# Performance work log

Measured on AMD Instinct MI355X. Metric: run time of the kernel, lower is better.

Reference implementation:

```python
"""Two-layer interleaved hybrid decoder trunk (causal).

Layer 0: macaron half-step SwiGLU -> Griffin recurrent block (RG-LRU) -> macaron half-step SwiGLU.
Layer 1: macaron half-step SwiGLU -> LongNet-style mixture of dilated sliding-window attentions
         (QK-norm, shared T5 relative-position bias, groups merged by softmax denominators) -> half-step SwiGLU.
Input  x: (BATCH, SEQ, D_MODEL) float32.  Output: (BATCH, SEQ, D_MODEL).
"""
import math
import jax, jax.numpy as jnp
from jax import lax

D_MODEL = 1024
BATCH = 8
SEQ = 2048
DEPTH = 2

N_MIXERS = 2
N_A_LAYERS = (DEPTH + 1) // 2
N_B_LAYERS = DEPTH // 2
RMS_EPS = 1e-6

D_FF = 2816
FFN_RES = 0.5

D_RNN = 1280
N_RNN_BLOCKS = 10
RNN_BLOCK = D_RNN // N_RNN_BLOCKS
CONV_WIDTH = 4
LRU_C = 8.0

HEAD_DIM = 64
HEADS_PER_GROUP = D_MODEL // HEAD_DIM
DILATION_GROUPS = ((128, 1), (512, 4), (2048, 16))
N_GROUPS = len(DILATION_GROUPS)
N_ATT_HEADS = N_GROUPS * HEADS_PER_GROUP
QKV_WIDTH = 3 * N_ATT_HEADS * HEAD_DIM
ATT_OUT_WIDTH = HEADS_PER_GROUP * HEAD_DIM
N_BUCKETS = 32
MAX_DISTANCE = 2048


def rms_norm(x, g):
    xf = x.astype(jnp.float32)
    y = xf * lax.rsqrt(jnp.mean(xf * xf, axis=-1, keepdims=True) + RMS_EPS)
    return (y * g.astype(jnp.float32)).astype(x.dtype)


def swiglu(x, w_in, w_out):
    gate, up = jnp.split(x @ w_in, 2, axis=-1)
    return (jax.nn.silu(gate) * up) @ w_out


def rglru_mixer(x, w_in, conv_w, conv_b, w_a, b_a, w_x, b_x, lam, w_out):
    B, S, _ = x.shape
    gate, u = jnp.split(x @ w_in, 2, axis=-1)
    up = jnp.pad(u, ((0, 0), (CONV_WIDTH - 1, 0), (0, 0)))
    conv = conv_b
    for k in range(CONV_WIDTH):
        conv = conv + up[:, k:k + S] * conv_w[k]
    uf = conv.astype(jnp.float32)
    ub = uf.reshape(B, S, N_RNN_BLOCKS, RNN_BLOCK)
    r = jax.nn.sigmoid(jnp.einsum('bsnc,ncd->bsnd', ub, w_a.astype(jnp.float32)).reshape(B, S, D_RNN) + b_a.astype(jnp.float32))
    i = jax.nn.sigmoid(jnp.einsum('bsnc,ncd->bsnd', ub, w_x.astype(jnp.float32)).reshape(B, S, D_RNN) + b_x.astype(jnp.float32))
    log_a = -LRU_C * r * jax.nn.softplus(-lam.astype(jnp.float32))
    a = jnp.exp(log_a)
    b = jnp.sqrt(-jnp.expm1(2.0 * log_a)) * (i * uf)

    def combine(left, right):
        a1, b1 = left
        a2, b2 = right
        return a1 * a2, a2 * b1 + b2

    _, h = lax.associative_scan(combine, (a, b), axis=1)
    y = h.astype(x.dtype) * jax.nn.gelu(gate)
    return y @ w_out


def t5_causal_bucket(dist):
    max_exact = N_BUCKETS // 2
    n = jnp.maximum(dist, 0)
    nf = jnp.maximum(n, 1).astype(jnp.float32)
    large = max_exact + (jnp.log(nf / max_exact) / math.log(MAX_DISTANCE / max_exact) * (N_BUCKETS - max_exact)).astype(jnp.int32)
    large = jnp.minimum(large, N_BUCKETS - 1)
    return jnp.where(n < max_exact, n, large)


def dilated_group(q, k, v, bias_tbl, window, dilation):
    B, S, H, Dh = q.shape
    d = dilation
    blk = window // dilation
    span = d * blk
    Sp = ((S + span - 1) // span) * span
    pad = ((0, 0), (0, Sp - S), (0, 0), (0, 0))
    L = Sp // d
    nb = L // blk

    def to_sub(t):
        t = jnp.pad(t, pad).reshape(B, L, d, H, Dh).transpose(0, 2, 1, 3, 4)
        return t.reshape(B, d, nb, blk, H, Dh)

    def with_prev(t):
        prev = jnp.pad(t, ((0, 0), (0, 0), (1, 0), (0, 0), (0, 0), (0, 0)))[:, :, :-1]
        return jnp.concatenate([prev, t], axis=3)

    qs = to_sub(q).astype(jnp.float32)
    ks = with_prev(to_sub(k)).astype(jnp.float32)
    vs = with_prev(to_sub(v))
    scores = jnp.einsum('brnqhc,brnkhc->brnhqk', qs, ks) * (HEAD_DIM ** -0.5)

    qi = jnp.arange(blk)[:, None]
    kj = jnp.arange(2 * blk)[None, :]
    dist = qi - kj + blk
    band = (dist >= 0) & (dist <= blk)
    key_exists = (jnp.arange(nb)[:, None, None] > 0) | (kj[None] >= blk)
    mask = (band[None] & key_exists)[:, None]
    bias = bias_tbl.astype(jnp.float32)[t5_causal_bucket(dist * d)].transpose(2, 0, 1)
    scores = jnp.where(mask, scores + bias, -jnp.inf)
    lse = jax.nn.logsumexp(scores, axis=-1)
    p = jnp.exp(scores - lse[..., None])
    o = jnp.einsum('brnhqk,brnkhc->brnqhc', p, vs.astype(jnp.float32))
    o = o.reshape(B, d, L, H, Dh).transpose(0, 2, 1, 3, 4).reshape(B, Sp, H, Dh)[:, :S]
    lse = lse.transpose(0, 1, 2, 4, 3).reshape(B, d, L, H).transpose(0, 2, 1, 3).reshape(B, Sp, H)[:, :S]
    return o, lse


def dilated_attention(x, w_qkv, q_gain, k_gain, rel_bias, w_o):
    B, S, _ = x.shape
    qkv = (x @ w_qkv).reshape(B, S, 3, N_GROUPS, HEADS_PER_GROUP, HEAD_DIM)
    q = rms_norm(qkv[:, :, 0], q_gain)
    k = rms_norm(qkv[:, :, 1], k_gain)
    v = qkv[:, :, 2]
    outs, lses = [], []
    for g, (window, dilation) in enumerate(DILATION_GROUPS):
        tbl = rel_bias[:, g * HEADS_PER_GROUP:(g + 1) * HEADS_PER_GROUP]
        o, lse = dilated_group(q[:, :, g], k[:, :, g], v[:, :, g], tbl, window, dilation)
        outs.append(o)
        lses.append(lse)
    wts = jax.nn.softmax(jnp.stack(lses, axis=0), axis=0)
    o = jnp.einsum('gbsh,gbshc->bshc', wts, jnp.stack(outs, axis=0))
    return o.reshape(B, S, ATT_OUT_WIDTH).astype(x.dtype) @ w_o


def setup_inputs(seed: int = 0) -> dict:
    key = jax.random.key(seed)
    ks = jax.random.split(key, 24)
    nrm = jax.random.normal
    f32 = jnp.float32
    x = nrm(ks[0], (BATCH, SEQ, D_MODEL), f32)
    norm_g = 1.0 + 0.05 * nrm(ks[1], (DEPTH, 3, D_MODEL), f32)
    ffn_w_in = nrm(ks[2], (DEPTH, 2, D_MODEL, 2 * D_FF), f32) * D_MODEL ** -0.5
    ffn_w_out = nrm(ks[3], (DEPTH, 2, D_FF, D_MODEL), f32) * D_FF ** -0.5
    rnn_w_in = nrm(ks[4], (N_A_LAYERS, D_MODEL, 2 * D_RNN), f32) * D_MODEL ** -0.5
    rnn_conv_w = nrm(ks[5], (N_A_LAYERS, CONV_WIDTH, D_RNN), f32) * CONV_WIDTH ** -0.5
    rnn_conv_b = 0.02 * nrm(ks[6], (N_A_LAYERS, D_RNN), f32)
    rnn_w_a = nrm(ks[7], (N_A_LAYERS, N_RNN_BLOCKS, RNN_BLOCK, RNN_BLOCK), f32) * RNN_BLOCK ** -0.5
    rnn_b_a = 0.02 * nrm(ks[8], (N_A_LAYERS, D_RNN), f32)
    rnn_w_x = nrm(ks[9], (N_A_LAYERS, N_RNN_BLOCKS, RNN_BLOCK, RNN_BLOCK), f32) * RNN_BLOCK ** -0.5
    rnn_b_x = 0.02 * nrm(ks[10], (N_A_LAYERS, D_RNN), f32)
    a_c = jax.random.uniform(ks[11], (N_A_LAYERS, D_RNN), f32, 0.9, 0.999)
    a_base = a_c ** (1.0 / LRU_C)
    rnn_lambda = jnp.log(a_base) - jnp.log1p(-a_base)
    rnn_w_out = nrm(ks[12], (N_A_LAYERS, D_RNN, D_MODEL), f32) * D_RNN ** -0.5
    att_w_qkv = nrm(ks[13], (N_B_LAYERS, D_MODEL, QKV_WIDTH), f32) * D_MODEL ** -0.5
    att_q_gain = 1.0 + 0.05 * nrm(ks[14], (N_B_LAYERS, HEAD_DIM), f32)
    att_k_gain = 1.0 + 0.05 * nrm(ks[15], (N_B_LAYERS, HEAD_DIM), f32)
    att_w_o = nrm(ks[16], (N_B_LAYERS, ATT_OUT_WIDTH, D_MODEL), f32) * ATT_OUT_WIDTH ** -0.5
    rel_bias = 0.5 * nrm(ks[17], (N_BUCKETS, N_ATT_HEADS), f32)
    return {'x': x, 'norm_g': norm_g, 'ffn_w_in': ffn_w_in, 'ffn_w_out': ffn_w_out,
            'rnn_w_in': rnn_w_in, 'rnn_conv_w': rnn_conv_w, 'rnn_conv_b': rnn_conv_b,
            'rnn_w_a': rnn_w_a, 'rnn_b_a': rnn_b_a, 'rnn_w_x': rnn_w_x, 'rnn_b_x': rnn_b_x,
            'rnn_lambda': rnn_lambda, 'rnn_w_out': rnn_w_out,
            'att_w_qkv': att_w_qkv, 'att_q_gain': att_q_gain, 'att_k_gain': att_k_gain,
            'att_w_o': att_w_o, 'rel_bias': rel_bias}


def reference(x, norm_g, ffn_w_in, ffn_w_out, rnn_w_in, rnn_conv_w, rnn_conv_b,
              rnn_w_a, rnn_b_a, rnn_w_x, rnn_b_x, rnn_lambda, rnn_w_out,
              att_w_qkv, att_q_gain, att_k_gain, att_w_o, rel_bias):
    for layer in range(DEPTH):
        g = norm_g[layer]
        x = x + FFN_RES * swiglu(rms_norm(x, g[0]), ffn_w_in[layer, 0], ffn_w_out[layer, 0])
        h = rms_norm(x, g[1])
        j = layer // N_MIXERS
        if layer % N_MIXERS == 0:
            x = x + rglru_mixer(h, rnn_w_in[j], rnn_conv_w[j], rnn_conv_b[j], rnn_w_a[j], rnn_b_a[j],
                                rnn_w_x[j], rnn_b_x[j], rnn_lambda[j], rnn_w_out[j])
        else:
            x = x + dilated_attention(h, att_w_qkv[j], att_q_gain[j], att_k_gain[j], rel_bias, att_w_o[j])
        x = x + FFN_RES * swiglu(rms_norm(x, g[2]), ffn_w_in[layer, 1], ffn_w_out[layer, 1])
    return x
```

## Files before the change

kernel.hip:

```cpp
#include <hip/hip_runtime.h>
#include <cstdio>
#include <cstdint>

#ifndef SINGLE_LAUNCH
#define SINGLE_LAUNCH 1
#define DUP_MASK 0u
#define DUP_N 1
#define DUP_SKIP_EPI 0
#endif

namespace pg8 {
#define PG8_LAS __attribute__((address_space(3)))
typedef unsigned short bf16_t;
typedef short bf16x8 __attribute__((ext_vector_type(8)));
typedef float f32x4 __attribute__((ext_vector_type(4)));
typedef unsigned u32x4 __attribute__((ext_vector_type(4)));
constexpr int BM = 256, BK = 64, HALF = 128, HTB = HALF * BK * 2, STAGE_BYTES = 8 * HTB, NXCD = 8, WGM = 8;

__host__ __device__ __forceinline__ int lds_byte(int r, int c) { const int st = (r >> 4) * 2 + (c >> 5), rr = r & 15, cc = c & 31, ob = rr * 64 + cc * 2; return st * 1024 + (ob ^ (((ob >> 9) & 1) << 5)); }
__host__ __device__ __forceinline__ void stage_rc(int b, int& R, int& C) { const int st = b / 1024, sb = b % 1024, swz = sb ^ (((sb >> 9) & 1) << 5); R = (st >> 1) * 16 + swz / 64; C = (st & 1) * 32 + (swz % 64) / 2; }
__host__ __device__ __forceinline__ int perm32(int rho) { const int n = rho >> 4, i = rho & 15; return 8 * (i >> 2) + 4 * n + (i & 3); }

struct Unit { int pm, pn; };
struct Gemm { const bf16_t* A; const bf16_t* Bt; int M, N, K; };
// ... 361 lines not shown
#pragma unroll
        for (int bj = 0; bj < 2; ++bj)
#pragma unroll
            for (int n = 0; n < 2; ++n) { gv[bj][n] = (f32x4){1.f, 1.f, 1.f, 1.f}; if (kind < 2) gv[bj][n] = *(const LAS f32x4*)(gtab + kind * 64 + 32 * bj + 8 * fq + 4 * n); }
#pragma unroll
        for (int ai = 0; ai < 2; ++ai)
#pragma unroll
            for (int m = 0; m < 4; ++m) {
                const int rl = ai * 128 + wr * 64 + m * 16 + fr, row = u.pm * 256 + rl;
                const float rs = rtab[ui * 256 + rl];
                f32x4 v[2][2]; float ss = 0.f;
#pragma unroll
                for (int bj = 0; bj < 2; ++bj)
#pragma unroll
                    for (int n = 0; n < 2; ++n) { v[bj][n] = acc[ai][bj][m][n] * rs; const f32x4 t = v[bj][n] * v[bj][n]; ss += (t[0] + t[1]) + (t[2] + t[3]); }
                float rn = 1.f;
                if (kind < 2) { ss += __shfl_xor(ss, 16); ss += __shfl_xor(ss, 32); rn = rsqrtf(ss * (1.0f / HD) + RMS_EPS); }
                const int b = row >> 11, t = row & 2047, rres = t & ((1 << l2d) - 1), l = t >> l2d, L = 2048 >> l2d;
                bf16* dst = slab + ((size_t)(b * 16 + h) * 2048 + rres * L + l) * 64 + 8 * fq;
#pragma unroll
                for (int bj = 0; bj < 2; ++bj) {
                    const f32x4 a0 = v[bj][0] * gv[bj][0] * rn, a1 = v[bj][1] * gv[bj][1] * rn;
                    v4u w; w.x = pg8::cvt_pk_bf16(a0[0], a0[1]); w.y = pg8::cvt_pk_bf16(a0[2], a0[3]); w.z = pg8::cvt_pk_bf16(a1[0], a1[1]); w.w = pg8::cvt_pk_bf16(a1[2], a1[3]);
                    *(v4u*)(dst + 32 * bj) = w;
                }
            }
    }
};

struct Args { const float* in[18]; float* out; unsigned char* ws; int ph_lo, ph_hi; };
enum { I_X = 0, I_NORMG, I_FFN_WIN, I_FFN_WOUT, I_RNN_WIN, I_CONV_W, I_CONV_B, I_WA, I_BA, I_WX, I_BX, I_LAM, I_RNN_WOUT, I_WQKV, I_QGAIN, I_KGAIN, I_WO, I_RELB };

struct Ctx { LAS unsigned char* lds; int tid, lane, wave, G, vcu; unsigned char* ws; };

typedef short v4i16_t __attribute__((ext_vector_type(4)));
__device__ __forceinline__ v4i16_t vtr16(const LAS unsigned char* p) { return __builtin_amdgcn_ds_read_tr16_b64_v4i16((LAS v4i16_t*)p); }
enum { CM_NONE = 0, CM_FFN = 1, CM_QKV = 2 };
__device__ __forceinline__ int colmap(int mode, int vr) {
    if (mode == CM_FFN) { const int pn = vr >> 8, w = vr & 255; return (w >> 7) * FF + 128 * pn + (w & 127); }
    if (mode == CM_QKV) { const int pn = vr >> 8, w = vr & 255, bj = w >> 7, wc = (w >> 5) & 3, j = w & 31; return 256 * pn + 64 * wc + 32 * bj + j; }
    return vr;
}
__device__ __forceinline__ void transpose_item(const float* W, int K, int N, const float* gvec, bf16* WT, int mode, LAS unsigned char* scr, int item, int lane) {
    const int nblk = N / 64, kb = item / nblk, nb = item - kb * nblk, k0 = 64 * kb, vr0 = 64 * nb;
    const int col4 = lane & 15, rsub = lane >> 4, nsrc = colmap(mode, vr0 + 32 * (col4 >> 3)) + (col4 & 7) * 4;
    const float* src = W + (size_t)(k0 + rsub) * N + nsrc;
    f32x4 w[16];
#pragma unroll
    for (int i = 0; i < 16; ++i) w[i] = *(const GAS f32x4*)(src + (size_t)(4 * i) * N);
    if (gvec) {
#pragma unroll
        for (int i = 0; i < 16; ++i) w[i] = w[i] * gvec[k0 + 4 * i + rsub];
    }
#pragma unroll
    for (int i = 0; i < 16; ++i) { v2u p; p.x = pg8::cvt_pk_bf16(w[i][0], w[i][1]); p.y = pg8::cvt_pk_bf16(w[i][2], w[i][3]);
        *(LAS v2u*)(scr + (col4 >> 3) * 4096 + (4 * i + rsub) * 64 + (col4 & 7) * 8) = p; }
    const int q = (lane & 15) >> 2, p4 = lane & 3, gidx = lane >> 4;
#pragma unroll
    for (int r = 0; r < 8; ++r) { const int nb16 = r >> 1, kh = r & 1, kbase = 32 * kh + 8 * gidx;
        const LAS unsigned char* a = scr + (nb16 >> 1) * 4096 + (kbase + q) * 64 + ((nb16 & 1) * 16 + 4 * p4) * 2;
        const v4i16_t lo = vtr16(a), hi = vtr16(a + 4 * 64);
        v4u o; { const v2u l2 = __builtin_bit_cast(v2u, lo), h2 = __builtin_bit_cast(v2u, hi); o.x = l2.x; o.y = l2.y; o.z = h2.x; o.w = h2.y; }
        *(GAS v4u*)(WT + (size_t)(vr0 + nb16 * 16 + (lane & 15)) * K + k0 + kbase) = o; }
}
struct MatJob { const float* W; int K, N; const float* g; bf16* WT; int mode; };
__device__ __forceinline__ MatJob mat_job(const Ctx& C, const Args& a, int idx) {
    unsigned char* ws = C.ws; const float* ng = a.in[I_NORMG]; MatJob j;
    switch (idx) {
    case 0: j = MatJob{a.in[I_FFN_WIN] + (size_t)0 * D * 2 * FF, D, 2 * FF, ng + 0 * D, (bf16*)(ws + WS_WIN0), CM_FFN}; break;
    case 1: j = MatJob{a.in[I_FFN_WOUT] + (size_t)0 * FF * D, FF, D, nullptr, (bf16*)(ws + WS_WOUT0), CM_NONE}; break;
    case 2: j = MatJob{a.in[I_RNN_WIN], D, 2 * DRNN, ng + 1 * D, (bf16*)(ws + WS_WRIN), CM_NONE}; break;
    case 3: j = MatJob{a.in[I_RNN_WOUT], DRNN, D, nullptr, (bf16*)(ws + WS_WROUT), CM_NONE}; break;
    case 4: j = MatJob{a.in[I_FFN_WIN] + (size_t)1 * D * 2 * FF, D, 2 * FF, ng + 2 * D, (bf16*)(ws + WS_WIN1), CM_FFN}; break;
    case 5: j = MatJob{a.in[I_FFN_WOUT] + (size_t)1 * FF * D, FF, D, nullptr, (bf16*)(ws + WS_WOUT1), CM_NONE}; break;
    case 6: j = MatJob{a.in[I_FFN_WIN] + (size_t)2 * D * 2 * FF, D, 2 * FF, ng + 3 * D, (bf16*)(ws + WS_WIN2), CM_FFN}; break;
    case 7: j = MatJob{a.in[I_FFN_WOUT] + (size_t)2 * FF * D, FF, D, nullptr, (bf16*)(ws + WS_WOUT2), CM_NONE}; break;
    case 8: j = MatJob{a.in[I_WQKV], D, NQKV, ng + 4 * D, (bf16*)(ws + WS_WQKV), CM_QKV}; break;
    case 9: j = MatJob{a.in[I_WO], D, D, nullptr, (bf16*)(ws + WS_WO), CM_NONE}; break;
    case 10: j = MatJob{a.in[I_FFN_WIN] + (size_t)3 * D * 2 * FF, D, 2 * FF, ng + 5 * D, (bf16*)(ws + WS_WIN3), CM_FFN}; break;
    default: j = MatJob{a.in[I_FFN_WOUT] + (size_t)3 * FF * D, FF, D, nullptr, (bf16*)(ws + WS_WOUT3), CM_NONE}; break;
    }
    return j;
}
__device__ __forceinline__ void convert_mats(const Ctx& C, const Args& a, int first, int last) {
    LAS unsigned char* scr = C.lds + C.wave * 8192;
    const int gw = C.vcu * NWAVES + C.wave, NGW = C.G * NWAVES;
    int base = 0;
    for (int mi = first; mi < last; ++mi) {
        const MatJob j = mat_job(C, a, mi); const int cnt = (j.K / 64) * (j.N / 64);
        int it = (gw - base) % NGW; if (it < 0) it += NGW;
        for (; it < cnt; it += NGW) transpose_item(j.W, j.K, j.N, j.g, j.WT, j.mode, scr, it, C.lane);
        base += cnt;
    }
}
__device__ __forceinline__ int t5_bucket(int n) {
    if (n < 16) return n;
    int b = 16;
    b += (n >= 22) + (n >= 30) + (n >= 40) + (n >= 54) + (n >= 73) + (n >= 99) + (n >= 134) + (n >= 182) + (n >= 246) + (n >= 332) + (n >= 450) + (n >= 609) + (n >= 825) + (n >= 1117) + (n >= 1513);
    return b;
}
__device__ __forceinline__ void p_prologue(const Ctx& C, const Args& a) {
    convert_mats(C, a, 0, 10);
    const int gw = C.vcu * NWAVES + C.wave, NGW = C.G * NWAVES;
    {   LAS unsigned char* scr = C.lds + C.wave * 8192;
        for (int it = gw; it < 2 * NBLK * 4; it += NGW) { const int which = it / (NBLK * 4), r = it % (NBLK * 4), blk = r >> 2, sub = r & 3;
            const float* W = (which ? a.in[I_WX] : a.in[I_WA]) + (size_t)blk * RBLK * RBLK; bf16* WT = (bf16*)(C.ws + (which ? WS_WX : WS_WA)) + (size_t)blk * RBLK * RBLK;
            transpose_item(W, RBLK, RBLK, nullptr, WT, CM_NONE, scr, sub, C.lane); } }
    const float* x = a.in[I_X]; bf16* xb = (bf16*)(C.ws + WS_XB); float* ssq = (float*)(C.ws + WS_SSQ);
    for (int m = gw; m < M; m += NGW) {
        const GAS f32x4* xr = (const GAS f32x4*)(x + (size_t)m * D) + C.lane; f32x4 v[4]; float s = 0.f;
#pragma unroll
        for (int j = 0; j < 4; ++j) { v[j] = xr[64 * j]; s += (v[j].x * v[j].x + v[j].y * v[j].y) + (v[j].z * v[j].z + v[j].w * v[j].w); }
        s = wave_sum(s);
        GAS v2u* o8 = (GAS v2u*)(xb + (size_t)m * D) + C.lane;
#pragma unroll
        for (int j = 0; j < 4; ++j) { v2u w; w.x = pk2(v[j].x, v[j].y); w.y = pk2(v[j].z, v[j].w); o8[64 * j] = w; }
        if (C.lane < 16) ssq[(size_t)m * 16 + C.lane] = (C.lane == 0) ? s : 0.f;
    }
    float* bt = (float*)(C.ws + WS_BIAS); const float* rb = a.in[I_RELB];
    for (int i = blockIdx.x * 512 + C.tid; i < 48 * 129; i += C.G * 512) { const int gh = i / 129, dist = i - gh * 129, g = gh >> 4;
        bt[gh * 132 + dist] = rb[t5_bucket(dist << (2 * g)) * 48 + gh] * LOG2E; }
}

typedef float f32x16 __attribute__((ext_vector_type(16)));
typedef short bf16x8v __attribute__((ext_vector_type(8)));
constexpr int RM_WB = 0, RM_WB_GATE = 64 * 272, RM_UF = 36864, RM_UF_ROW = 272, RM_CW = RM_UF + 256 * RM_UF_ROW, RM_CMP = RM_CW + 2560, RM_END = RM_CMP + 2 * 2 * 8 * 64 * 4;
static_assert(RM_WB + 2 * RM_WB_GATE <= RM_UF && RM_END <= RING_BYTES, "rnn-mid LDS map");
__device__ __forceinline__ bf16x8v pack8(const float (&v)[8]) {
    v4u w; w.x = pg8::cvt_pk_bf16(v[0], v[1]); w.y = pg8::cvt_pk_bf16(v[2], v[3]); w.z = pg8::cvt_pk_bf16(v[4], v[5]); w.w = pg8::cvt_pk_bf16(v[6], v[7]);
    return __builtin_bit_cast(bf16x8v, w);
}
__device__ __forceinline__ void p_rnn_mid(const Ctx& C, const Args& a) {
    const bf16* U = (const bf16*)(C.ws + WS_U); const bf16* Gb = (const bf16*)(C.ws + WS_G); bf16* Y = (bf16*)(C.ws + WS_Y);
    const bf16* WAb = (const bf16*)(C.ws + WS_WA); const bf16* WXb = (const bf16*)(C.ws + WS_WX);
    LAS unsigned char* L = C.lds;
    LAS float* CW = (LAS float*)(L + RM_CW); LAS float* CMP = (LAS float*)(L + RM_CMP);
    const int wave = C.wave;
    for (int item = blockIdx.x; item < BATCH * NBLK * 2; item += C.G) {
        const int b = item / (NBLK * 2), n = (item % (NBLK * 2)) >> 1, half = item & 1;
        int tid = C.tid; asm volatile("" : "+v"(tid));
        const int lane = tid & 63, r32 = lane & 31, hh = lane >> 5;
        __syncthreads();
#pragma unroll
        for (int p = 0; p < 4; ++p) { const int idx = p * 512 + tid, gate = idx >> 10, rem = idx & 1023, row = rem >> 4, c16 = rem & 15;
            const v4u w = *(const v4u*)((gate ? WXb : WAb) + (size_t)(n * 128 + 64 * half + row) * 128 + c16 * 8);
            *(LAS v4u*)(L + RM_WB + gate * RM_WB_GATE + row * 272 + c16 * 16) = w; }
        CW[tid] = a.in[I_CONV_W][(tid >> 7) * DRNN + n * 128 + (tid & 127)];
        if (tid < 128) CW[512 + tid] = a.in[I_CONV_B][n * 128 + tid];
        __syncthreads();
        float ba[2], bx[2], spl[2], Ht[2];
#pragma unroll
        for (int cb = 0; cb < 2; ++cb) { const int ch = n * 128 + 64 * half + 32 * cb + r32; ba[cb] = a.in[I_BA][ch]; bx[cb] = a.in[I_BX][ch];
            spl[cb] = -8.0f * LOG2E * log1pf(expf(-a.in[I_LAM][ch])); Ht[cb] = 0.f; }
        for (int tile = 0; tile < 8; ++tile) {
            const int tposw = tile * 256 + wave * 32;
            const size_t tok0 = (size_t)b * SEQ + tposw;
            bf16x8v af[8];
            v4u uu[8][4];
            {   const int tp = tposw + r32;
#pragma unroll
                for (int s = 0; s < 8; ++s)
#pragma unroll
                    for (int k = 0; k < 4; ++k) { const int back = (tp - (3 - k) >= 0) ? (3 - k) : 0;
                        uu[s][k] = *(const v4u*)(U + (tok0 + r32 - back) * DRNN + n * 128 + 16 * s + 8 * hh); }
                if (tp < 3) {
#pragma unroll
                    for (int s = 0; s < 8; ++s)
#pragma unroll
                        for (int k = 0; k < 3; ++k) if (tp - (3 - k) < 0) uu[s][k] = (v4u){0u, 0u, 0u, 0u};
                }
            }
#pragma unroll
            for (int s = 0; s < 8; ++s) {
                const int c0 = 16 * s + 8 * hh;
                float v[8];
                { const f32x4 b0 = *(const LAS f32x4*)(CW + 512 + c0), b1 = *(const LAS f32x4*)(CW + 512 + c0 + 4);
                  v[0] = b0[0]; v[1] = b0[1]; v[2] = b0[2]; v[3] = b0[3]; v[4] = b1[0]; v[5] = b1[1]; v[6] = b1[2]; v[7] = b1[3]; }
#pragma unroll
                for (int k = 0; k < 4; ++k) { const f32x4 w0 = *(const LAS f32x4*)(CW + k * 128 + c0), w1 = *(const LAS f32x4*)(CW + k * 128 + c0 + 4);
                    v[0] += w0[0] * bf_lo(uu[s][k].x); v[1] += w0[1] * bf_hi(uu[s][k].x); v[2] += w0[2] * bf_lo(uu[s][k].y); v[3] += w0[3] * bf_hi(uu[s][k].y);
                    v[4] += w1[0] * bf_lo(uu[s][k].z); v[5] += w1[1] * bf_hi(uu[s][k].z); v[6] += w1[2] * bf_lo(uu[s][k].w); v[7] += w1[3] * bf_hi(uu[s][k].w); }
                af[s] = pack8(v);
                if ((s >> 2) == half) { LAS float* d = (LAS float*)(L + RM_UF + (wave * 32 + r32) * RM_UF_ROW) + (c0 - 64 * half);
                    *(LAS f32x4*)d = (f32x4){v[0], v[1], v[2], v[3]}; *(LAS f32x4*)(d + 4) = (f32x4){v[4], v[5], v[6], v[7]}; }
            }
            f32x16 acc[2][2];
#pragma unroll
            for (int gt = 0; gt < 2; ++gt)
#pragma unroll
                for (int cb = 0; cb < 2; ++cb)
#pragma unroll
                    for (int e = 0; e < 16; ++e) acc[gt][cb][e] = 0.f;
#pragma unroll
            for (int s = 0; s < 8; ++s)
#pragma unroll
                for (int gt = 0; gt < 2; ++gt)
#pragma unroll
                    for (int cb = 0; cb < 2; ++cb) {
                        const bf16x8v bfr = *(const LAS bf16x8v*)(L + RM_WB + gt * RM_WB_GATE + (32 * cb + r32) * 272 + (16 * s + 8 * hh) * 2);
                        acc[gt][cb] = __builtin_amdgcn_mfma_f32_32x32x16_bf16(af[s], bfr, acc[gt][cb], 0, 0, 0);
                    }
            float gv[2][16];
#pragma unroll
            for (int cb = 0; cb < 2; ++cb)
#pragma unroll
                for (int e = 0; e < 16; ++e) {
                    const int tl = (e & 3) + 8 * (e >> 2) + 4 * hh;
                    const float uf = *((const LAS float*)(L + RM_UF + (wave * 32 + tl) * RM_UF_ROW) + 32 * cb + r32);
                    const float r = fast_sigmoid(acc[0][cb][e] + ba[cb]), ii = fast_sigmoid(acc[1][cb][e] + bx[cb]);
                    const float av = __builtin_amdgcn_exp2f(r * spl[cb]);
                    const float bv = __builtin_amdgcn_sqrtf(fmaxf(1.f - av * av, 0.f)) * (ii * uf);
                    acc[0][cb][e] = av; acc[1][cb][e] = bv;
                    gv[cb][e] = bf2f(Gb[(tok0 + tl) * DRNN + n * 128 + 64 * half + 32 * cb + r32]);
                }
            float A0[2][4], B0[2][4], A1[2][4], B1[2][4];
            const int par = tile & 1;
#pragma unroll
            for (int cb = 0; cb < 2; ++cb) {
                float Aw = 1.f, Bw = 0.f;
#pragma unroll
                for (int q = 0; q < 4; ++q) {
                    const float a0 = acc[0][cb][4 * q], a1 = acc[0][cb][4 * q + 1], a2 = acc[0][cb][4 * q + 2], a3 = acc[0][cb][4 * q + 3];
                    const float Ag = (a0 * a1) * (a2 * a3);
                    const float Bg = ((acc[1][cb][4 * q] * a1 + acc[1][cb][4 * q + 1]) * a2 + acc[1][cb][4 * q + 2]) * a3 + acc[1][cb][4 * q + 3];
                    const float pA = __shfl_xor(Ag, 32), pB = __shfl_xor(Bg, 32);
                    A0[cb][q] = hh ? pA : Ag; B0[cb][q] = hh ? pB : Bg; A1[cb][q] = hh ? Ag : pA; B1[cb][q] = hh ? Bg : pB;
                    Bw = Bw * A0[cb][q] + B0[cb][q]; Aw *= A0[cb][q]; Bw = Bw * A1[cb][q] + B1[cb][q]; Aw *= A1[cb][q];
                }
                if (hh == 0) { CMP[((par * 2 + 0) * 8 + wave) * 64 + 32 * cb + r32] = Aw; CMP[((par * 2 + 1) * 8 + wave) * 64 + 32 * cb + r32] = Bw; }
            }
            __syncthreads();
#pragma unroll
            for (int cb = 0; cb < 2; ++cb) {
                float h = Ht[cb], hin = 0.f;
#pragma unroll
                for (int v = 0; v < 8; ++v) { const float Av = CMP[((par * 2 + 0) * 8 + v) * 64 + 32 * cb + r32], Bv = CMP[((par * 2 + 1) * 8 + v) * 64 + 32 * cb + r32];
                    hin = (v == wave) ? h : hin; h = Av * h + Bv; }
                Ht[cb] = h;
                float hc = hin;
#pragma unroll
                for (int q = 0; q < 4; ++q) {
                    const float c0 = hc; hc = A0[cb][q] * hc + B0[cb][q]; const float c1 = hc; hc = A1[cb][q] * hc + B1[cb][q];
                    float hv = hh ? c1 : c0;
#pragma unroll
                    for (int i = 0; i < 4; ++i) { const int e = 4 * q + i; hv = acc[0][cb][e] * hv + acc[1][cb][e];
                        const int tl = (e & 3) + 8 * (e >> 2) + 4 * hh;
                        Y[(tok0 + tl) * DRNN + n * 128 + 64 * half + 32 * cb + r32] = (bf16)f2bf(hv * gv[cb][e]); }
                }
            }
        }
    }
}
constexpr int AT_EXT = 0, AT_VT = 48 * 192 * 4;
struct AttnUnit { bf16* qbase; const bf16* kres; const bf16* vres; int l0, kb_lo, eoff, g, bh, llin0; };
__device__ __forceinline__ AttnUnit attn_unit(bf16* QKV, int it, int wave) {
    AttnUnit u; const size_t SLAB = (size_t)M * 1024;
    const int g = it >> 10, rem = it & 1023, bh = rem >> 3, chunk = (rem + (it >> 8)) & 7, l2d = 2 * g, L = SEQ >> l2d;
    u.g = g; u.bh = bh; u.llin0 = chunk * 256 + wave * 32; u.l0 = u.llin0 & (L - 1); u.kb_lo = (u.l0 - 128) > 0 ? (u.l0 - 128) : 0; u.eoff = (g * 16 + (bh & 15)) * 192;
    u.qbase = QKV + (size_t)g * SLAB + ((size_t)bh * SEQ + u.llin0) * HD;
    u.kres = u.qbase + 3 * SLAB - (size_t)u.l0 * HD; u.vres = u.qbase + 6 * SLAB - (size_t)u.l0 * HD;
    return u;
}
__device__ __forceinline__ void p_attn(const Ctx& C, const bool dry) {
    bf16* QKV = (bf16*)(C.ws + WS_QKV); float* LSE = (float*)(C.ws + WS_LSE); const float* bt = (const float*)(C.ws + WS_BIAS);
    LAS float* ext = (LAS float*)(C.lds + AT_EXT);
    LAS unsigned char* vt = C.lds + AT_VT + C.wave * 8192; LAS unsigned char* kt = vt + 4096;
    const int lane = C.lane, r32 = lane & 31, hh = lane >> 5, wave = C.wave, tid = C.tid;
    const int crow8 = lane >> 3, cch = lane & 7;
    const int vtr_off = (4 * hh + ((lane & 15) >> 2)) * 64 + ((lane >> 4) & 1) * 32 + (lane & 3) * 8;
    for (int i = tid; i < 48 * 192; i += 512) { const int gh = i / 192, dist = i - gh * 192 - 32; ext[i] = (dist >= 0 && dist <= 128) ? bt[gh * 132 + dist] : -1e30f; }
    __syncthreads();
    const int total = NGRP * BATCH * NHEAD * 8;
    int it = blockIdx.x;
    if (it >= total) return;
    AttnUnit cu = attn_unit(QKV, it, wave), nu = cu;
    v4u qfn[4], kfn[4], vvn[4];
#define AT_LOADKV(U, KB) do { const bf16* kblk_ = (U).kres + (size_t)(KB) * HD; const bf16* vblk_ = (U).vres + (size_t)(KB) * HD; \
        _Pragma("unroll") for (int i_ = 0; i_ < 4; ++i_) { vvn[i_] = *(const v4u*)(vblk_ + (8 * i_ + crow8) * HD + cch * 8); kfn[i_] = *(const v4u*)(kblk_ + (8 * i_ + crow8) * HD + cch * 8); } } while (0)
#define AT_LOADQ(U) do { _Pragma("unroll") for (int i_ = 0; i_ < 4; ++i_) qfn[i_] = *(const v4u*)((U).qbase + (8 * i_ + crow8) * HD + cch * 8); } while (0)
#define AT_TILE2FRAG(RAW, FR) do { _Pragma("unroll") for (int i_ = 0; i_ < 4; ++i_) *(LAS v4u*)(kt + (8 * i_ + crow8) * 128 + ((cch ^ crow8) << 4)) = RAW[i_]; \
        _Pragma("unroll") for (int s_ = 0; s_ < 4; ++s_) FR[s_] = *(const LAS bf16x8v*)(kt + r32 * 128 + (((2 * s_ + hh) ^ (r32 & 7)) << 4)); } while (0)
    AT_LOADQ(cu); AT_LOADKV(cu, cu.l0);
    for (;;) {
        bf16x8v qf[4];
        AT_TILE2FRAG(qfn, qf);
        f32x16 o0, o1;
#pragma unroll
        for (int e = 0; e < 16; ++e) { o0[e] = 0.f; o1[e] = 0.f; }
        float mrow = -1e30f, lsum = 0.f;
        const bool has_next = (it + C.G) < total;
        for (int kb = cu.l0; kb >= cu.kb_lo; kb -= 32) {
            v4u vv[4], kraw[4]; bf16x8v kf[4];
#pragma unroll
            for (int i = 0; i < 4; ++i) { vv[i] = vvn[i]; kraw[i] = kfn[i]; }
            if (kb - 32 >= cu.kb_lo) { AT_LOADKV(cu, kb - 32); }
            else if (has_next) { nu = attn_unit(QKV, it + C.G, wave); AT_LOADQ(nu); AT_LOADKV(nu, nu.l0); }
#pragma unroll
            for (int i = 0; i < 4; ++i) *(LAS v4u*)(vt + (cch >> 2) * 2048 + (8 * i + crow8) * 64 + (cch & 3) * 16) = vv[i];
            AT_TILE2FRAG(kraw, kf);
            f32x16 p;
#pragma unroll
            for (int e = 0; e < 16; ++e) p[e] = 0.f;
#pragma unroll
            for (int s = 0; s < 4; ++s) p = __builtin_amdgcn_mfma_f32_32x32x16_bf16(kf[s], qf[s], p, 0, 0, 0);
            const int eb = cu.eoff + cu.l0 + r32 - kb - 4 * hh + 32;
            float bm = -1e30f;
#pragma unroll
            for (int e = 0; e < 16; ++e) { p[e] += ext[eb - ((e & 3) + 8 * (e >> 2))]; bm = fmaxf(bm, p[e]); }
            bm = fmaxf(bm, __shfl_xor(bm, 32));
            const float mn = fmaxf(mrow, bm), alpha = __builtin_amdgcn_exp2f(mrow - mn); mrow = mn;
            float ps = 0.f;
#pragma unroll
            for (int e = 0; e < 16; ++e) { p[e] = __builtin_amdgcn_exp2f(p[e] - mn); ps += p[e]; }
            lsum = lsum * alpha + ps;
#pragma unroll
            for (int e = 0; e < 16; ++e) { o0[e] *= alpha; o1[e] *= alpha; }
            bf16x8v pf[2];
#pragma unroll
            for (int s = 0; s < 2; ++s) { const float t8[8] = {p[8 * s], p[8 * s + 1], p[8 * s + 2], p[8 * s + 3], p[8 * s + 4], p[8 * s + 5], p[8 * s + 6], p[8 * s + 7]}; pf[s] = pack8(t8); }
#pragma unroll
            for (int s = 0; s < 2; ++s) {
                const v4i16_t a00 = vtr16(vt + 0 * 2048 + (16 * s) * 64 + vtr_off), a01 = vtr16(vt + 0 * 2048 + (16 * s + 8) * 64 + vtr_off);
                const v4i16_t a10 = vtr16(vt + 1 * 2048 + (16 * s) * 64 + vtr_off), a11 = vtr16(vt + 1 * 2048 + (16 * s + 8) * 64 + vtr_off);
                const bf16x8v va0 = (bf16x8v){a00[0], a00[1], a00[2], a00[3], a01[0], a01[1], a01[2], a01[3]};
                const bf16x8v va1 = (bf16x8v){a10[0], a10[1], a10[2], a10[3], a11[0], a11[1], a11[2], a11[3]};
                o0 = __builtin_amdgcn_mfma_f32_32x32x16_bf16(va0, pf[s], o0, 0, 0, 0);
                o1 = __builtin_amdgcn_mfma_f32_32x32x16_bf16(va1, pf[s], o1, 0, 0, 0);
            }
        }
        const float ltot = lsum + __shfl_xor(lsum, 32), inv = 1.f / ltot;
#pragma unroll
        for (int q = 0; q < 4; ++q) {
            v2u w0, w1;
            w0.x = pg8::cvt_pk_bf16(o0[4 * q] * inv, o0[4 * q + 1] * inv); w0.y = pg8::cvt_pk_bf16(o0[4 * q + 2] * inv, o0[4 * q + 3] * inv);
            w1.x = pg8::cvt_pk_bf16(o1[4 * q] * inv, o1[4 * q + 1] * inv); w1.y = pg8::cvt_pk_bf16(o1[4 * q + 2] * inv, o1[4 * q + 3] * inv);
            *(LAS v2u*)(kt + r32 * 128 + ((q ^ (r32 & 7)) << 4) + 8 * hh) = w0; *(LAS v2u*)(kt + r32 * 128 + (((4 + q) ^ (r32 & 7)) << 4) + 8 * hh) = w1;
        }
        if (!dry)
#pragma unroll
        for (int i = 0; i < 4; ++i) { const v4u w = *(const LAS v4u*)(kt + (8 * i + crow8) * 128 + ((cch ^ crow8) << 4)); *(v4u*)(cu.qbase + (8 * i + crow8) * HD + cch * 8) = w; }
        if (hh == 0) { const int l2d = 2 * cu.g, L = SEQ >> l2d, llin = cu.llin0 + r32, rres = llin >> (11 - l2d), l = llin & (L - 1), t = (l << l2d) + rres, row = (cu.bh >> 4) * SEQ + t;
            LSE[((size_t)cu.g * M + row) * 16 + (cu.bh & 15)] = mrow + log2f(ltot); }
        if (!has_next) break;
        it += C.G; cu = nu;
    }
#undef AT_LOADKV
#undef AT_LOADQ
#undef AT_TILE2FRAG
}
__device__ __forceinline__ void p_merge(const Ctx& C, const Args& a) {
    const bf16* QKV = (const bf16*)(C.ws + WS_QKV); const float* LSE = (const float*)(C.ws + WS_LSE); bf16* ATT = (bf16*)(C.ws + WS_ATT);
    for (int idx = blockIdx.x * 512 + C.tid; idx < M * 16 * 8; idx += C.G * 512) {
        const int ch = idx & 7, h = (idx >> 3) & 15, row = idx >> 7, b = row >> 11, t = row & 2047;
        float ls[3], mxl = -INFINITY;
#pragma unroll
        for (int g = 0; g < 3; ++g) { ls[g] = LSE[((size_t)g * M + row) * 16 + h]; mxl = fmaxf(mxl, ls[g]); }
        float acc[8], wsum = 0.f;
#pragma unroll
        for (int e = 0; e < 8; ++e) acc[e] = 0.f;
#pragma unroll
        for (int g = 0; g < 3; ++g) { const float w = exp2f(ls[g] - mxl); wsum += w; const int l2d = 2 * g, rres = t & ((1 << l2d) - 1), l = t >> l2d, L = SEQ >> l2d;
            const v4u v = *(const v4u*)(QKV + (size_t)g * ((size_t)M * 1024) + ((size_t)(b * 16 + h) * SEQ + rres * L + l) * HD + 8 * ch);
            acc[0] += w * bf_lo(v.x); acc[1] += w * bf_hi(v.x); acc[2] += w * bf_lo(v.y); acc[3] += w * bf_hi(v.y); acc[4] += w * bf_lo(v.z); acc[5] += w * bf_hi(v.z); acc[6] += w * bf_lo(v.w); acc[7] += w * bf_hi(v.w); }
        const float inv = 1.f / wsum; v4u o; o.x = pk2(acc[0] * inv, acc[1] * inv); o.y = pk2(acc[2] * inv, acc[3] * inv); o.z = pk2(acc[4] * inv, acc[5] * inv); o.w = pk2(acc[6] * inv, acc[7] * inv);
        *(v4u*)(ATT + (size_t)row * 1024 + h * 64 + 8 * ch) = o;
    }
    convert_mats(C, a, 10, 12);
}

enum { PH_PROLOGUE = 0, PH_FFN_IN_0, PH_FFN_OUT_0, PH_RNN_IN, PH_RNN_MID, PH_RNN_OUT, PH_FFN_IN_1, PH_FFN_OUT_1,
       PH_FFN_IN_2, PH_FFN_OUT_2, PH_QKV, PH_ATTN, PH_MERGE, PH_WO, PH_FFN_IN_3, PH_FFN_OUT_3, NPHASE };

__global__ void __launch_bounds__(NWAVES * 64, 2) fwd_kernel(Args args) {
    extern __shared__ __attribute__((aligned(16))) unsigned char lds_raw[];
    Ctx C; C.lds = (LAS unsigned char*)lds_raw; C.tid = threadIdx.x; C.lane = C.tid & 63; C.wave = __builtin_amdgcn_readfirstlane(C.tid >> 6);
    C.G = gridDim.x; { const int bx = blockIdx.x; C.vcu = (C.G % 8 == 0) ? (bx % 8) * (C.G / 8) + bx / 8 : bx; }
    C.ws = args.ws;
    volatile LAS unsigned* MISC = (volatile LAS unsigned*)(C.lds + MISC_OFF);
    for (int u = C.tid; u < (LDS_BYTES - LDSCTL_OFF) / 4; u += NWAVES * 64) ((LAS unsigned*)(C.lds + LDSCTL_OFF))[u] = 0u;
    __syncthreads();
    unsigned* ctl = (unsigned*)args.ws;
    XcdBarrier bar; bar.bar = ctl + CW_BAR; bar.x = 0; bar.st = nullptr;
    const bool multi = (args.ph_hi - args.ph_lo) > 1;
    if (multi) bar = xcd_barrier_post(ctl + CW_BAR, MISC + 8);
    unsigned char* ws = args.ws;
    float* ssq = (float*)(ws + WS_SSQ); bf16* xb = (bf16*)(ws + WS_XB);
    for (int ph = args.ph_lo; ph < args.ph_hi; ++ph) {
        for (int rep = ((DUP_MASK >> ph) & 1u) ? DUP_N : 0; rep >= 0; --rep) {
        const bool dry = rep > 0;
        { int t_ = threadIdx.x; asm volatile("" : "+v"(t_)); C.tid = t_; C.lane = t_ & 63; }
        switch (ph) {
        case PH_PROLOGUE: p_prologue(C, args); break;
        case PH_FFN_IN_0: case PH_FFN_IN_1: case PH_FFN_IN_2: case PH_FFN_IN_3: {
            const bf16* Bt = (const bf16*)(ws + (ph == PH_FFN_IN_0 ? WS_WIN0 : ph == PH_FFN_IN_1 ? WS_WIN1 : ph == PH_FFN_IN_2 ? WS_WIN2 : WS_WIN3));
            bf16* act = (bf16*)(ws + (ph == PH_FFN_IN_3 ? WS_ACT3 : WS_ACT));
            pg8::Gemm g{xb, Bt, M, 2 * FF, D}; pg8::StaticOrder S; S.init(M, 2 * FF, C.G, (int)blockIdx.x);
            fill_rstd(C.lds, S, ssq, C.tid);
            EpiSwiGLU E{(const LAS float*)(C.lds + RSTD_OFF), act, dry && DUP_SKIP_EPI};
            pg8::gemm_phase<EpiSwiGLU, pg8::StaticOrder, true, true>(C.lds, g, S, E);
        } break;
        case PH_FFN_OUT_0: case PH_FFN_OUT_1: case PH_FFN_OUT_2: case PH_FFN_OUT_3: case PH_RNN_OUT: case PH_WO: {
            const bf16* A; const bf16* Bt; int K; float scale = 0.5f; const float* xin = args.out;
            if (ph == PH_FFN_OUT_0) { A = (const bf16*)(ws + WS_ACT); Bt = (const bf16*)(ws + WS_WOUT0); K = FF; xin = args.in[I_X]; }
            else if (ph == PH_FFN_OUT_1) { A = (const bf16*)(ws + WS_ACT); Bt = (const bf16*)(ws + WS_WOUT1); K = FF; }
            else if (ph == PH_FFN_OUT_2) { A = (const bf16*)(ws + WS_ACT); Bt = (const bf16*)(ws + WS_WOUT2); K = FF; }
            else if (ph == PH_FFN_OUT_3) { A = (const bf16*)(ws + WS_ACT3); Bt = (const bf16*)(ws + WS_WOUT3); K = FF; }
            else if (ph == PH_RNN_OUT) { A = (const bf16*)(ws + WS_Y); Bt = (const bf16*)(ws + WS_WROUT); K = DRNN; scale = 1.f; }
            else { A = (const bf16*)(ws + WS_ATT); Bt = (const bf16*)(ws + WS_WO); K = D; scale = 1.f; }
            if (dry && ph != PH_FFN_OUT_0) scale = 0.f;
            pg8::Gemm g{A, Bt, M, D, K}; pg8::StaticOrder S; S.init(M, D, C.G, (int)blockIdx.x);
            EpiRes E{xin, args.out, xb, ssq, scale};
            pg8::gemm_phase<EpiRes, pg8::StaticOrder, false, true>(C.lds, g, S, E);
        } break;
        case PH_RNN_IN: {
            pg8::Gemm g{xb, (const bf16*)(ws + WS_WRIN), M, 2 * DRNN, D}; pg8::StaticOrder S; S.init(M, 2 * DRNN, C.G, (int)blockIdx.x);
            fill_rstd(C.lds, S, ssq, C.tid);
            EpiRnnIn E{(const LAS float*)(C.lds + RSTD_OFF), (bf16*)(ws + WS_G), (bf16*)(ws + WS_U)};
            pg8::gemm_phase<EpiRnnIn, pg8::StaticOrder, true, true>(C.lds, g, S, E);
        } break;
        case PH_RNN_MID: p_rnn_mid(C, args); break;
        case PH_QKV: {
            pg8::Gemm g{xb, (const bf16*)(ws + WS_WQKV), M, NQKV, D}; pg8::StaticOrder S; S.init(M, NQKV, C.G, (int)blockIdx.x);
            if (C.tid < 128) ((LAS float*)(C.lds + GAIN_OFF))[C.tid] = (C.tid < 64) ? args.in[I_QGAIN][C.tid] * (0.125f * LOG2E) : args.in[I_KGAIN][C.tid - 64];
            fill_rstd(C.lds, S, ssq, C.tid);
            EpiQKV E{(const LAS float*)(C.lds + RSTD_OFF), (const LAS float*)(C.lds + GAIN_OFF), (bf16*)(ws + WS_QKV), dry && DUP_SKIP_EPI};
            pg8::gemm_phase<EpiQKV, pg8::StaticOrder, true, true>(C.lds, g, S, E);
        } break;
        case PH_ATTN: p_attn(C, dry); break;
        case PH_MERGE: p_merge(C, args); break;
        default: break;
        }
        if (dry || ph + 1 < args.ph_hi) xcd_barrier(bar);
        }
    }
}

extern "C" void kernel_launch(void* const* d_in, const int* in_sizes, int n_in, void* d_out, int out_size, void* d_ws, size_t ws_size, hipStream_t stream) {
    static int grid = 0;
    if (grid == 0) {
        if (n_in != 18 || in_sizes[0] != M * D || out_size != M * D || ws_size < WS_END) { fprintf(stderr, "kernel_launch: unexpected shapes (n_in %d, in0 %d, out %d, ws %zu)\n", n_in, n_in > 0 ? in_sizes[0] : -1, out_size, ws_size); grid = -1; return; }
        int dev = 0, cus = 0, per_cu = 0;
        if (hipGetDevice(&dev) != hipSuccess || hipDeviceGetAttribute(&cus, hipDeviceAttributeMultiprocessorCount, dev) != hipSuccess) { fprintf(stderr, "kernel_launch: device query failed\n"); grid = -1; return; }
        if (hipFuncSetAttribute((const void*)fwd_kernel, hipFuncAttributeMaxDynamicSharedMemorySize, LDS_BYTES) != hipSuccess) { fprintf(stderr, "kernel_launch: hipFuncSetAttribute failed\n"); grid = -1; return; }
        if (hipOccupancyMaxActiveBlocksPerMultiprocessor(&per_cu, (const void*)fwd_kernel, NWAVES * 64, LDS_BYTES) != hipSuccess || per_cu < 1) { fprintf(stderr, "kernel_launch: occupancy query says %d blocks per CU\n", per_cu); (void)hipGetLastError(); grid = -1; return; }
        grid = cus;
    }
    if (grid < 0) return;
    if (hipMemsetAsync(d_ws, 0, CTL_ZERO_BYTES, stream) != hipSuccess) { fprintf(stderr, "kernel_launch: memset failed\n"); return; }
    Args a{};
    for (int i = 0; i < 18; ++i) a.in[i] = (const float*)d_in[i];
    a.out = (float*)d_out; a.ws = (unsigned char*)d_ws;
#if SINGLE_LAUNCH
    a.ph_lo = 0; a.ph_hi = NPHASE;
    hipLaunchKernelGGL(fwd_kernel, dim3(grid), dim3(NWAVES * 64), LDS_BYTES, stream, a);
#else
    for (int ph = 0; ph < NPHASE; ++ph) { a.ph_lo = ph; a.ph_hi = ph + 1; hipLaunchKernelGGL(fwd_kernel, dim3(grid), dim3(NWAVES * 64), LDS_BYTES, stream, a); }
#endif
}
```

Measured before the change: 1.894 ms.

## Stage RNN-mid conv inputs and gate in LDS; defer weight conversion into idle blocks

The RG-LRU mid phase now loads each tile's U window and gate values once, with coalesced vector loads, into a per-wave swizzled LDS tile. Before, the kernel did many redundant strided global loads per lane plus scalar gate loads. The fp32 conv output needed by the recurrence is pulled out through an identity-matrix MFMA instead of an LDS round trip, and Y is written back as coalesced vector stores. Conversion of weight matrices 3-9 moves from the prologue into the rnn-mid phase, run by spare blocks (or after the work items), to shorten the prologue. In exchange it adds LDS usage, extra MFMAs and scheduling barriers, and the weight conversion now competes with the recurrent work.

```diff
diff --git a/kernel.hip b/kernel.hip
--- a/kernel.hip
+++ b/kernel.hip
@@ -467,9 +467,8 @@
     }
     return j;
 }
-__device__ __forceinline__ void convert_mats(const Ctx& C, const Args& a, int first, int last) {
+__device__ __forceinline__ void convert_mats(const Ctx& C, const Args& a, int first, int last, int gw, int NGW) {
     LAS unsigned char* scr = C.lds + C.wave * 8192;
-    const int gw = C.vcu * NWAVES + C.wave, NGW = C.G * NWAVES;
     int base = 0;
     for (int mi = first; mi < last; ++mi) {
         const MatJob j = mat_job(C, a, mi); const int cnt = (j.K / 64) * (j.N / 64);
@@ -485,8 +484,8 @@
     return b;
 }
 __device__ __forceinline__ void p_prologue(const Ctx& C, const Args& a) {
-    convert_mats(C, a, 0, 10);
     const int gw = C.vcu * NWAVES + C.wave, NGW = C.G * NWAVES;
+    convert_mats(C, a, 0, 3, gw, NGW);
     {   LAS unsigned char* scr = C.lds + C.wave * 8192;
         for (int it = gw; it < 2 * NBLK * 4; it += NGW) { const int which = it / (NBLK * 4), r = it % (NBLK * 4), blk = r >> 2, sub = r & 3;
             const float* W = (which ? a.in[I_WX] : a.in[I_WA]) + (size_t)blk * RBLK * RBLK; bf16* WT = (bf16*)(C.ws + (which ? WS_WX : WS_WA)) + (size_t)blk * RBLK * RBLK;
@@ -509,8 +508,8 @@
 
 typedef float f32x16 __attribute__((ext_vector_type(16)));
 typedef short bf16x8v __attribute__((ext_vector_type(8)));
-constexpr int RM_WB = 0, RM_WB_GATE = 64 * 272, RM_UF = 36864, RM_UF_ROW = 272, RM_CW = RM_UF + 256 * RM_UF_ROW, RM_CMP = RM_CW + 2560, RM_END = RM_CMP + 2 * 2 * 8 * 64 * 4;
-static_assert(RM_WB + 2 * RM_WB_GATE <= RM_UF && RM_END <= RING_BYTES, "rnn-mid LDS map");
+constexpr int RM_WB = 0, RM_WB_GATE = 64 * 272, RM_CW = 36864, RM_CMP = RM_CW + 2560, RM_TILE = 49152, RM_TILE_BYTES = 36 * 256, RM_END = RM_TILE + 8 * RM_TILE_BYTES;
+static_assert(RM_WB + 2 * RM_WB_GATE <= RM_CW && RM_CMP + 2 * 2 * 8 * 64 * 4 <= RM_TILE && RM_END <= RING_BYTES, "rnn-mid LDS map");
 __device__ __forceinline__ bf16x8v pack8(const float (&v)[8]) {
     v4u w; w.x = pg8::cvt_pk_bf16(v[0], v[1]); w.y = pg8::cvt_pk_bf16(v[2], v[3]); w.z = pg8::cvt_pk_bf16(v[4], v[5]); w.w = pg8::cvt_pk_bf16(v[6], v[7]);
     return __builtin_bit_cast(bf16x8v, w);
@@ -521,6 +520,7 @@
     LAS unsigned char* L = C.lds;
     LAS float* CW = (LAS float*)(L + RM_CW); LAS float* CMP = (LAS float*)(L + RM_CMP);
     const int wave = C.wave;
+    LAS unsigned char* wt = L + RM_TILE + wave * RM_TILE_BYTES;
     for (int item = blockIdx.x; item < BATCH * NBLK * 2; item += C.G) {
         const int b = item / (NBLK * 2), n = (item % (NBLK * 2)) >> 1, half = item & 1;
         int tid = C.tid; asm volatile("" : "+v"(tid));
@@ -537,66 +537,71 @@
 #pragma unroll
         for (int cb = 0; cb < 2; ++cb) { const int ch = n * 128 + 64 * half + 32 * cb + r32; ba[cb] = a.in[I_BA][ch]; bx[cb] = a.in[I_BX][ch];
             spl[cb] = -8.0f * LOG2E * log1pf(expf(-a.in[I_LAM][ch])); Ht[cb] = 0.f; }
+        bf16x8v idf[2];
+#pragma unroll
+        for (int sp = 0; sp < 2; ++sp)
+#pragma unroll
+            for (int j = 0; j < 8; ++j) idf[sp][j] = (16 * sp + 8 * hh + j == r32) ? (short)0x3F80 : (short)0;
+        const int urow = lane >> 4, uch = lane & 15, grow = lane >> 3, gch = lane & 7;
+        v4u uraw[9], graw[4];
+#define RM_LOADU(TILE) do { const int tp_ = (TILE) * 256 + wave * 32; const int ub_ = (b * SEQ + tp_ - 3 + urow) * DRNN + n * 128 + uch * 8;        \
+        _Pragma("unroll") for (int i_ = 0; i_ < 9; ++i_) uraw[i_] = *(const v4u*)(U + (ptrdiff_t)(ub_ + i_ * 4 * DRNN)); \
+        if (tp_ == 0 && urow < 3) uraw[0] = (v4u){0u, 0u, 0u, 0u};         } while (0)
+#define RM_LOADG(TILE) do { const int gb_ = (b * SEQ + (TILE) * 256 + wave * 32 + grow) * DRNN + n * 128 + 64 * half + gch * 8; \
+        _Pragma("unroll") for (int i_ = 0; i_ < 4; ++i_) graw[i_] = *(const v4u*)(Gb + (unsigned)(gb_ + i_ * 8 * DRNN)); } while (0)
         for (int tile = 0; tile < 8; ++tile) {
             const int tposw = tile * 256 + wave * 32;
             const size_t tok0 = (size_t)b * SEQ + tposw;
+            LAS float* CWt = CW; LAS unsigned char* WBt = L + RM_WB; asm volatile("" : "+v"(CWt), "+v"(WBt));
+            RM_LOADU(tile); RM_LOADG(tile);
+#pragma unroll
+            for (int i = 0; i < 9; ++i) { const int rl = 4 * i + urow; *(LAS v4u*)(wt + rl * 256 + ((uch ^ (rl & 15)) << 4)) = uraw[i]; }
             bf16x8v af[8];
-            v4u uu[8][4];
-            {   const int tp = tposw + r32;
-#pragma unroll
-                for (int s = 0; s < 8; ++s)
-#pragma unroll
-                    for (int k = 0; k < 4; ++k) { const int back = (tp - (3 - k) >= 0) ? (3 - k) : 0;
-                        uu[s][k] = *(const v4u*)(U + (tok0 + r32 - back) * DRNN + n * 128 + 16 * s + 8 * hh); }
-                if (tp < 3) {
-#pragma unroll
-                    for (int s = 0; s < 8; ++s)
-#pragma unroll
-                        for (int k = 0; k < 3; ++k) if (tp - (3 - k) < 0) uu[s][k] = (v4u){0u, 0u, 0u, 0u};
-                }
-            }
 #pragma unroll
             for (int s = 0; s < 8; ++s) {
                 const int c0 = 16 * s + 8 * hh;
                 float v[8];
-                { const f32x4 b0 = *(const LAS f32x4*)(CW + 512 + c0), b1 = *(const LAS f32x4*)(CW + 512 + c0 + 4);
+                { const f32x4 b0 = *(const LAS f32x4*)(CWt + 512 + c0), b1 = *(const LAS f32x4*)(CWt + 512 + c0 + 4);
                   v[0] = b0[0]; v[1] = b0[1]; v[2] = b0[2]; v[3] = b0[3]; v[4] = b1[0]; v[5] = b1[1]; v[6] = b1[2]; v[7] = b1[3]; }
 #pragma unroll
-                for (int k = 0; k < 4; ++k) { const f32x4 w0 = *(const LAS f32x4*)(CW + k * 128 + c0), w1 = *(const LAS f32x4*)(CW + k * 128 + c0 + 4);
-                    v[0] += w0[0] * bf_lo(uu[s][k].x); v[1] += w0[1] * bf_hi(uu[s][k].x); v[2] += w0[2] * bf_lo(uu[s][k].y); v[3] += w0[3] * bf_hi(uu[s][k].y);
-                    v[4] += w1[0] * bf_lo(uu[s][k].z); v[5] += w1[1] * bf_hi(uu[s][k].z); v[6] += w1[2] * bf_lo(uu[s][k].w); v[7] += w1[3] * bf_hi(uu[s][k].w); }
+                for (int k = 0; k < 4; ++k) { const f32x4 w0 = *(const LAS f32x4*)(CWt + k * 128 + c0), w1 = *(const LAS f32x4*)(CWt + k * 128 + c0 + 4);
+                    const v4u uu = *(const LAS v4u*)(wt + (r32 + k) * 256 + (((2 * s + hh) ^ ((r32 + k) & 15)) << 4));
+                    v[0] += w0[0] * bf_lo(uu.x); v[1] += w0[1] * bf_hi(uu.x); v[2] += w0[2] * bf_lo(uu.y); v[3] += w0[3] * bf_hi(uu.y);
+                    v[4] += w1[0] * bf_lo(uu.z); v[5] += w1[1] * bf_hi(uu.z); v[6] += w1[2] * bf_lo(uu.w); v[7] += w1[3] * bf_hi(uu.w); }
                 af[s] = pack8(v);
-                if ((s >> 2) == half) { LAS float* d = (LAS float*)(L + RM_UF + (wave * 32 + r32) * RM_UF_ROW) + (c0 - 64 * half);
-                    *(LAS f32x4*)d = (f32x4){v[0], v[1], v[2], v[3]}; *(LAS f32x4*)(d + 4) = (f32x4){v[4], v[5], v[6], v[7]}; }
+                __builtin_amdgcn_sched_barrier(0);
             }
-            f32x16 acc[2][2];
-#pragma unroll
-            for (int gt = 0; gt < 2; ++gt)
-#pragma unroll
-                for (int cb = 0; cb < 2; ++cb)
-#pragma unroll
-                    for (int e = 0; e < 16; ++e) acc[gt][cb][e] = 0.f;
+#pragma unroll
+            for (int i = 0; i < 4; ++i) *(LAS v4u*)(wt + (8 * i + grow) * 128 + gch * 16) = graw[i];
+            f32x16 acc[2][2], ufa[2];
+#pragma unroll
+            for (int cb = 0; cb < 2; ++cb)
+#pragma unroll
+                for (int e = 0; e < 16; ++e) { acc[0][cb][e] = 0.f; acc[1][cb][e] = 0.f; ufa[cb][e] = 0.f; }
 #pragma unroll
             for (int s = 0; s < 8; ++s)
 #pragma unroll
                 for (int gt = 0; gt < 2; ++gt)
 #pragma unroll
                     for (int cb = 0; cb < 2; ++cb) {
-                        const bf16x8v bfr = *(const LAS bf16x8v*)(L + RM_WB + gt * RM_WB_GATE + (32 * cb + r32) * 272 + (16 * s + 8 * hh) * 2);
+                        const bf16x8v bfr = *(const LAS bf16x8v*)(WBt + gt * RM_WB_GATE + (32 * cb + r32) * 272 + (16 * s + 8 * hh) * 2);
                         acc[gt][cb] = __builtin_amdgcn_mfma_f32_32x32x16_bf16(af[s], bfr, acc[gt][cb], 0, 0, 0);
+                        if (gt == 1 && cb == 1 && (s & 1)) __builtin_amdgcn_sched_barrier(0);
                     }
-            float gv[2][16];
 #pragma unroll
             for (int cb = 0; cb < 2; ++cb)
 #pragma unroll
+                for (int sp = 0; sp < 2; ++sp) { const bf16x8v asel = half ? af[4 + 2 * cb + sp] : af[2 * cb + sp];
+                    ufa[cb] = __builtin_amdgcn_mfma_f32_32x32x16_bf16(asel, idf[sp], ufa[cb], 0, 0, 0); }
+#pragma unroll
+            for (int cb = 0; cb < 2; ++cb)
+#pragma unroll
                 for (int e = 0; e < 16; ++e) {
-                    const int tl = (e & 3) + 8 * (e >> 2) + 4 * hh;
-                    const float uf = *((const LAS float*)(L + RM_UF + (wave * 32 + tl) * RM_UF_ROW) + 32 * cb + r32);
+                    const float uf = ufa[cb][e];
                     const float r = fast_sigmoid(acc[0][cb][e] + ba[cb]), ii = fast_sigmoid(acc[1][cb][e] + bx[cb]);
                     const float av = __builtin_amdgcn_exp2f(r * spl[cb]);
                     const float bv = __builtin_amdgcn_sqrtf(fmaxf(1.f - av * av, 0.f)) * (ii * uf);
                     acc[0][cb][e] = av; acc[1][cb][e] = bv;
-                    gv[cb][e] = bf2f(Gb[(tok0 + tl) * DRNN + n * 128 + 64 * half + 32 * cb + r32]);
                 }
             float A0[2][4], B0[2][4], A1[2][4], B1[2][4];
             const int par = tile & 1;
@@ -630,11 +635,20 @@
 #pragma unroll
                     for (int i = 0; i < 4; ++i) { const int e = 4 * q + i; hv = acc[0][cb][e] * hv + acc[1][cb][e];
                         const int tl = (e & 3) + 8 * (e >> 2) + 4 * hh;
-                        Y[(tok0 + tl) * DRNN + n * 128 + 64 * half + 32 * cb + r32] = (bf16)f2bf(hv * gv[cb][e]); }
+                        LAS bf16* gp = (LAS bf16*)(wt + tl * 128 + (32 * cb + r32) * 2);
+                        *gp = (bf16)f2bf(hv * bf2f(*gp)); }
                 }
             }
+#pragma unroll
+            for (int i = 0; i < 4; ++i) { const v4u w = *(const LAS v4u*)(wt + (8 * i + grow) * 128 + gch * 16);
+                *(v4u*)(Y + (unsigned)(((int)tok0 + 8 * i + grow) * DRNN + n * 128 + 64 * half + gch * 8)) = w; }
         }
-    }
+#undef RM_LOADU
+#undef RM_LOADG
+    }
+    const int nitems = BATCH * NBLK * 2;
+    if (C.G > nitems) { if ((int)blockIdx.x >= nitems) convert_mats(C, a, 3, 10, ((int)blockIdx.x - nitems) * NWAVES + wave, (C.G - nitems) * NWAVES); }
+    else { __syncthreads(); convert_mats(C, a, 3, 10, (int)blockIdx.x * NWAVES + wave, C.G * NWAVES); }
 }
 constexpr int AT_EXT = 0, AT_VT = 48 * 192 * 4;
 struct AttnUnit { bf16* qbase; const bf16* kres; const bf16* vres; int l0, kb_lo, eoff, g, bh, llin0; };
@@ -750,7 +764,7 @@
         const float inv = 1.f / wsum; v4u o; o.x = pk2(acc[0] * inv, acc[1] * inv); o.y = pk2(acc[2] * inv, acc[3] * inv); o.z = pk2(acc[4] * inv, acc[5] * inv); o.w = pk2(acc[6] * inv, acc[7] * inv);
         *(v4u*)(ATT + (size_t)row * 1024 + h * 64 + 8 * ch) = o;
     }
-    convert_mats(C, a, 10, 12);
+    convert_mats(C, a, 10, 12, C.vcu * NWAVES + C.wave, C.G * NWAVES);
 }
 
 enum { PH_PROLOGUE = 0, PH_FFN_IN_0, PH_FFN_OUT_0, PH_RNN_IN, PH_RNN_MID, PH_RNN_OUT, PH_FFN_IN_1, PH_FFN_OUT_1,
@@ -768,12 +782,12 @@
     XcdBarrier bar; bar.bar = ctl + CW_BAR; bar.x = 0; bar.st = nullptr;
     const bool multi = (args.ph_hi - args.ph_lo) > 1;
     if (multi) bar = xcd_barrier_post(ctl + CW_BAR, MISC + 8);
-    unsigned char* ws = args.ws;
-    float* ssq = (float*)(ws + WS_SSQ); bf16* xb = (bf16*)(ws + WS_XB);
     for (int ph = args.ph_lo; ph < args.ph_hi; ++ph) {
         for (int rep = ((DUP_MASK >> ph) & 1u) ? DUP_N : 0; rep >= 0; --rep) {
         const bool dry = rep > 0;
         { int t_ = threadIdx.x; asm volatile("" : "+v"(t_)); C.tid = t_; C.lane = t_ & 63; }
+        unsigned char* ws = args.ws; asm volatile("" : "+s"(ws));
+        C.ws = ws; float* ssq = (float*)(ws + WS_SSQ); bf16* xb = (bf16*)(ws + WS_XB);
         switch (ph) {
         case PH_PROLOGUE: p_prologue(C, args); break;
         case PH_FFN_IN_0: case PH_FFN_IN_1: case PH_FFN_IN_2: case PH_FFN_IN_3: {
```

Measured after the change: 1.878 ms. Within noise of the previous version (-0.9%).
